# Kernel optimization log

Hardware: AMD Instinct MI355X
Metric: run time of the kernel (lower is better)

## Reference

```python
"""One layer of a hybrid bidirectional encoder trunk applied to two request batches
with the same parameter arrays.

Layer (pre-norm, plain residuals):
  xn = RMSNorm(x)
  [q|k|v|u|Bg|Cg|gate_logits] = xn @ w_in                (one combined projection)
  a  = 2-D neighbourhood attention(q, k, v) over the token grid (8 heads x 64)
  c  = Bg * conv3_depthwise(Cg * u)                        (short gated conv, 512 ch)
  g_a, g_c = sigmoid(gate_logits + b_gate)                 (per-channel, D_MODEL wide)
  x  = x + (g_a * (a @ w_attn_branch) + g_c * (c @ w_conv_branch)) @ w_out
  x  = x + SwiGLU(RMSNorm(x))
y = RMSNorm_final(x)

Inputs : x_prompt (BATCH, SEQ, D_MODEL), x_sample (DEC_BATCH, DEC_SEQ, D_MODEL), weights.
Outputs: (y_prompt (BATCH, SEQ, D_MODEL), y_sample (DEC_BATCH, DEC_SEQ, D_MODEL)).
"""
import jax, jax.numpy as jnp
from jax import lax
import numpy as np

D_MODEL = 1024
BATCH = 8
SEQ = 8192
DEPTH = 1
DEC_BATCH = 2
DEC_SEQ = 8192

GRID_W = 64
N_HEADS = 8
HEAD_DIM = 64
D_ATTN = N_HEADS * HEAD_DIM
D_CONV = 512
CONV_W = 3
WIN_ROWS_MAX = 8
WIN_COLS = 16
COL_BLOCK = 16
KEY_COL_BLOCK = COL_BLOCK + WIN_COLS
N_COL_BLOCKS = GRID_W // COL_BLOCK
N_BRANCHES = 2
D_IN_PROJ = 3 * D_ATTN + 3 * D_CONV + N_BRANCHES * D_MODEL
D_FF = ((8 * D_MODEL + 3 * 256 - 1) // (3 * 256)) * 256
RMS_EPS = 1e-6
NEG_INF = -1e30


def rms_norm(x, g):
    xf = x.astype(jnp.float32)
    y = xf * lax.rsqrt(jnp.mean(xf * xf, axis=-1, keepdims=True) + RMS_EPS)
    return (y * g.astype(jnp.float32)).astype(x.dtype)


def neighbourhood_attention(q, k, v, rpb):
    """q, k, v: (B, L, D_ATTN); rpb: (N_HEADS, 2*WIN_ROWS_MAX-1, 2*WIN_COLS-1).
    Each query attends to the clamped min(8, ROWS) x 16 window of grid neighbours.
    Keys/values are gathered per query grid row: the row band via dynamic_slice,
    then a 32-column key block per 16-column query block, masked to the exact window."""
    bsz, seq_len, _ = q.shape
    rows = seq_len // GRID_W
    wr = min(WIN_ROWS_MAX, rows)
    qg = q.reshape(bsz, rows, N_COL_BLOCKS, COL_BLOCK, N_HEADS, HEAD_DIM)
    kg = k.reshape(bsz, rows, GRID_W, N_HEADS, HEAD_DIM)
    vg = v.reshape(bsz, rows, GRID_W, N_HEADS, HEAD_DIM)

    j = np.arange(N_COL_BLOCKS)
    kcol = np.clip(j * COL_BLOCK - WIN_COLS // 2, 0, GRID_W - KEY_COL_BLOCK)[:, None] + np.arange(KEY_COL_BLOCK)[None, :]
    qcol = j[:, None] * COL_BLOCK + np.arange(COL_BLOCK)[None, :]
    cstart = np.clip(qcol - WIN_COLS // 2, 0, GRID_W - WIN_COLS)
    valid = (kcol[:, None, :] >= cstart[:, :, None]) & (kcol[:, None, :] < cstart[:, :, None] + WIN_COLS)
    col_idx = np.clip(kcol[:, None, :] - qcol[:, :, None] + WIN_COLS - 1, 0, 2 * WIN_COLS - 2)
    valid = jnp.asarray(valid)
    rpb_cols = rpb[:, :, col_idx]
    scale = HEAD_DIM ** -0.5

    def row_step(r):
        rs = jnp.clip(r - wr // 2, 0, rows - wr)
        qb = lax.dynamic_index_in_dim(qg, r, axis=1, keepdims=False)
        kr = lax.dynamic_slice_in_dim(kg, rs, wr, axis=1)
        vr = lax.dynamic_slice_in_dim(vg, rs, wr, axis=1)
        kb = kr[:, :, kcol]
        vb = vr[:, :, kcol]
        s = jnp.einsum('bjqhd,bwjkhd->bhjqwk', qb, kb).astype(jnp.float32) * scale
        ri = rs + jnp.arange(wr) - r + (WIN_ROWS_MAX - 1)
        bias = jnp.take(rpb_cols, ri, axis=1).transpose(0, 2, 3, 1, 4)
        s = s + bias[None].astype(jnp.float32)
        s = jnp.where(valid[None, None, :, :, None, :], s, NEG_INF)
        sh = s.shape
        p = jax.nn.softmax(s.reshape(sh[:4] + (wr * KEY_COL_BLOCK,)), axis=-1).reshape(sh)
        return jnp.einsum('bhjqwk,bwjkhd->bjqhd', p.astype(v.dtype), vb)

    out = lax.map(row_step, jnp.arange(rows))
    return out.transpose(1, 0, 2, 3, 4, 5).reshape(bsz, seq_len, D_ATTN)


def short_conv(z, w):
    """Centred depthwise width-3 convolution over positions. z: (B, L, C), w: (3, C)."""
    zp = jnp.pad(z, ((0, 0), (1, 1), (0, 0)))
    return zp[:, :-2] * w[0] + zp[:, 1:-1] * w[1] + zp[:, 2:] * w[2]


def mixer(xn, w_in, b_gate, rpb, conv_w, w_attn_branch, w_conv_branch, w_out):
    proj = jnp.einsum('bld,de->ble', xn, w_in)
    splits = np.cumsum([D_ATTN, D_ATTN, D_ATTN, D_CONV, D_CONV, D_CONV])
    q, k, v, u, bg, cg, gl = jnp.split(proj, splits, axis=-1)
    a = neighbourhood_attention(q, k, v, rpb)
    c = bg * short_conv(cg * u, conv_w)
    gates = jax.nn.sigmoid(gl + b_gate)
    g_a, g_c = jnp.split(gates, 2, axis=-1)
    merged = g_a * jnp.einsum('ble,ed->bld', a, w_attn_branch) + g_c * jnp.einsum('ble,ed->bld', c, w_conv_branch)
    return jnp.einsum('bld,de->ble', merged, w_out)


def swiglu(xn, w_ffn_in, w_ffn_down):
    h = jnp.einsum('bld,df->blf', xn, w_ffn_in)
    gate, up = jnp.split(h, 2, axis=-1)
    return jnp.einsum('blf,fd->bld', jax.nn.silu(gate) * up, w_ffn_down)


def trunk(x, norm_mix_g, w_in, b_gate, rpb, conv_w, w_attn_branch, w_conv_branch, w_out,
          norm_ffn_g, w_ffn_in, w_ffn_down, norm_final_g):
    for i in range(DEPTH):
        x = x + mixer(rms_norm(x, norm_mix_g[i]), w_in[i], b_gate[i], rpb[i], conv_w[i],
                      w_attn_branch[i], w_conv_branch[i], w_out[i])
        x = x + swiglu(rms_norm(x, norm_ffn_g[i]), w_ffn_in[i], w_ffn_down[i])
    return rms_norm(x, norm_final_g)


def setup_inputs(seed: int = 0) -> dict:
    key = jax.random.key(seed)
    ks = jax.random.split(key, 16)
    f32 = jnp.float32
    n = lambda k, shape, s: jax.random.normal(k, shape, f32) * s
    return {
        "x_prompt": n(ks[0], (BATCH, SEQ, D_MODEL), 1.0),
        "x_sample": n(ks[1], (DEC_BATCH, DEC_SEQ, D_MODEL), 1.0),
        "norm_mix_g": 1.0 + n(ks[2], (DEPTH, D_MODEL), 0.02),
        "w_in": n(ks[3], (DEPTH, D_MODEL, D_IN_PROJ), D_MODEL ** -0.5),
        "b_gate": n(ks[4], (DEPTH, N_BRANCHES * D_MODEL), 0.02),
        "rpb": n(ks[5], (DEPTH, N_HEADS, 2 * WIN_ROWS_MAX - 1, 2 * WIN_COLS - 1), 0.5),
        "conv_w": n(ks[6], (DEPTH, CONV_W, D_CONV), CONV_W ** -0.5),
        "w_attn_branch": n(ks[7], (DEPTH, D_ATTN, D_MODEL), D_ATTN ** -0.5),
        "w_conv_branch": n(ks[8], (DEPTH, D_CONV, D_MODEL), D_CONV ** -0.5),
        "w_out": n(ks[9], (DEPTH, D_MODEL, D_MODEL), D_MODEL ** -0.5),
        "norm_ffn_g": 1.0 + n(ks[10], (DEPTH, D_MODEL), 0.02),
        "w_ffn_in": n(ks[11], (DEPTH, D_MODEL, 2 * D_FF), D_MODEL ** -0.5),
        "w_ffn_down": n(ks[12], (DEPTH, D_FF, D_MODEL), D_FF ** -0.5),
        "norm_final_g": 1.0 + n(ks[13], (D_MODEL,), 0.02),
    }


def reference(x_prompt, x_sample, norm_mix_g, w_in, b_gate, rpb, conv_w, w_attn_branch,
              w_conv_branch, w_out, norm_ffn_g, w_ffn_in, w_ffn_down, norm_final_g):
    y_prompt = trunk(x_prompt, norm_mix_g, w_in, b_gate, rpb, conv_w, w_attn_branch, w_conv_branch,
                     w_out, norm_ffn_g, w_ffn_in, w_ffn_down, norm_final_g)
    y_sample = trunk(x_sample, norm_mix_g, w_in, b_gate, rpb, conv_w, w_attn_branch, w_conv_branch,
                     w_out, norm_ffn_g, w_ffn_in, w_ffn_down, norm_final_g)
    return (y_prompt, y_sample)
```

## Files before the change

### kernel.hip

```cpp
#include <hip/hip_runtime.h>
#include <hip/hip_cooperative_groups.h>
#include <cstdio>
#include <cstdint>
namespace cg = cooperative_groups;

#define DI __device__ __forceinline__
#define LAS __attribute__((address_space(3)))
typedef unsigned short bf16_t;
typedef short bf16x8 __attribute__((ext_vector_type(8)));
typedef short s16x4 __attribute__((ext_vector_type(4)));
typedef float f32x4 __attribute__((ext_vector_type(4)));
typedef float f32x2 __attribute__((ext_vector_type(2)));
typedef unsigned u32x4 __attribute__((ext_vector_type(4)));
typedef unsigned u32x2 __attribute__((ext_vector_type(2)));
typedef __bf16 bf16x2n __attribute__((ext_vector_type(2)));

constexpr int M = 81920, MP = 65536, D = 1024, DA = 512, DFF = 2816, SEQ = 8192;
constexpr int NIN = 5120, NMAIN = 4608;
constexpr float RMS_EPS = 1e-6f, LOG2E = 1.4426950408889634f;
constexpr float QSCALE = 0.125f * LOG2E;
constexpr size_t MiB = 1u << 20;
constexpr size_t WS_WIN = 1 * MiB, WS_WA = 11 * MiB, WS_WC = 12 * MiB, WS_WOUT = 13 * MiB, WS_WFI = 15 * MiB, WS_WFD = 26 * MiB;
constexpr size_t WS_RSQ1 = 32 * MiB, WS_RSQ2 = 38 * MiB;
constexpr size_t WS_G = 44 * MiB, WS_Q = 364 * MiB, WS_K = 444 * MiB, WS_VT = 524 * MiB, WS_UBC = 604 * MiB, WS_XN = 844 * MiB;
constexpr size_t WS_AC = WS_XN, WS_MG = WS_Q, WS_X1B = WS_VT, WS_ACT = WS_G, WS_END = 1004 * MiB;
constexpr int LDS_BYTES = 135168;

DI unsigned pk2(float lo, float hi) { f32x2 v = {lo, hi}; return __builtin_bit_cast(unsigned, __builtin_convertvector(v, bf16x2n)); }
DI float bf_lo(unsigned w) { return __uint_as_float(w << 16); }
DI float bf_hi(unsigned w) { return __uint_as_float(w & 0xffff0000u); }
DI float fast_sigmoid(float v) { return __builtin_amdgcn_rcpf(1.0f + __builtin_amdgcn_exp2f(-v * LOG2E)); }

namespace pg8 {
constexpr int BM = 256, BK = 64, HALF = 128, HTB = HALF * BK * 2, STAGE_BYTES = 8 * HTB, NXCD = 8, WGM = 8;
DI int lds_byte(int r, int c) { const int st = (r >> 4) * 2 + (c >> 5), rr = r & 15, cc = c & 31, ob = rr * 64 + cc * 2; return st * 1024 + (ob ^ (((ob >> 9) & 1) << 5)); }
DI void stage_rc(int b, int& R, int& C) { const int st = b / 1024, sb = b % 1024, swz = sb ^ (((sb >> 9) & 1) << 5); R = (st >> 1) * 16 + swz / 64; C = (st & 1) * 32 + (swz % 64) / 2; }
DI int perm32(int rho) { const int n = rho >> 4, i = rho & 15; return 8 * (i >> 2) + 4 * n + (i & 3); }

struct Unit { int pm, pn; };
struct Gemm { const bf16_t* A; const bf16_t* Bt; int M, N, K, lda; };

struct StaticOrder {
    int nM, nN, nwg, G, c;
    DI void init(int M_, int N_, int G_, int c_) { nM = M_ / BM; nN = N_ / BM; nwg = nM * nN; G = G_; c = c_; }
    DI bool next(int i, Unit& u) const {
        const long L = (long)i * G + c; if (L >= nwg) return false;
        int wgid = (int)L; { const int q = nwg / NXCD, r = nwg % NXCD, xcd = wgid % NXCD, off = wgid / NXCD; wgid = (xcd < r ? xcd * (q + 1) : r * (q + 1) + (xcd - r) * q) + off; }
        const int nig = WGM * nN, gid = wgid / nig, fm = gid * WGM, gsz = (nM - fm) < WGM ? (nM - fm) : WGM;
        u.pm = fm + ((wgid % nig) % gsz); u.pn = (wgid % nig) / gsz; return true;
    }
};

template <class Epi, class Sched, bool ALIGN_EPI>
DI void gemm_phase(LAS unsigned char* lds, const Gemm g, const Sched& S, const Epi& E) {
    const int tid = threadIdx.x, wid = __builtin_amdgcn_readfirstlane(tid >> 6), lane = tid & 63, wr = wid >> 2, wc = wid & 3, fr = lane & 15, fq = lane >> 4;
    const int K = g.K, nt = K / BK, lda = g.lda;
    unsigned voffA[2], voffB[2];
#pragma unroll
    for (int i = 0; i < 2; ++i) { int R, C; stage_rc(tid * 16 + i * 8192, R, C); const int Rb = Epi::PERM ? ((R & ~31) + perm32(R & 31)) : R;
        voffA[i] = (unsigned)(R * lda + C) * 2u; voffB[i] = (unsigned)(Rb * K + C) * 2u; }
    const size_t kstep = (size_t)(BK * 2);
    const size_t hstepA = (size_t)HALF * lda * 2, hstepB = (size_t)HALF * K * 2;
    const size_t tstepA = 2 * hstepA, tstepB = 2 * hstepB;
    const unsigned ldsw = (unsigned)wid * 1024u;
    const int aoff = lds_byte(wr * 64 + fr, fq * 8), boff = lds_byte(wc * 32 + fr, fq * 8);
#define PG8_SA(b, h) (((b) * 2 + (h)) * HTB)
#define PG8_SB(b, h) ((4 + (b) * 2 + (h)) * HTB)
#define PG8_STAGE(bufoff, gbase, voff) do { _Pragma("unroll") for (int _i = 0; _i < 2; ++_i) \
        __builtin_amdgcn_global_load_lds((const unsigned*)((const char*)(gbase) + (voff)[_i]), (LAS unsigned*)(lds + (bufoff) + ldsw + _i * 8192), 16, 0, 0); } while (0)
#define PG8_LDA(dst, b, h) do { _Pragma("unroll") for (int m = 0; m < 4; ++m) _Pragma("unroll") for (int k = 0; k < 2; ++k) dst[m][k] = *(const LAS bf16x8*)(lds + PG8_SA(b, h) + aoff + m * 2048 + k * 1024); } while (0)
#define PG8_LDB(dst, b, h) do { _Pragma("unroll") for (int n = 0; n < 2; ++n) _Pragma("unroll") for (int k = 0; k < 2; ++k) dst[n][k] = *(const LAS bf16x8*)(lds + PG8_SB(b, h) + boff + n * 2048 + k * 1024); } while (0)
#define PG8_MMA(ai, bj, At, Bt) do { __builtin_amdgcn_s_setprio(1); _Pragma("unroll") for (int m = 0; m < 4; ++m) _Pragma("unroll") for (int n = 0; n < 2; ++n) _Pragma("unroll") for (int k = 0; k < 2; ++k) \
        acc[ai][bj][m][n] = __builtin_amdgcn_mfma_f32_16x16x32_bf16(Bt[n][k], At[m][k], acc[ai][bj][m][n], 0, 0, 0); __builtin_amdgcn_s_setprio(0); } while (0)
#define PG8_WAIT_V(n) asm volatile("s_waitcnt vmcnt(" #n ")" ::: "memory")
#define PG8_WAIT_L(n) asm volatile("s_waitcnt lgkmcnt(" #n ")" ::: "memory")
#define PG8_BAR __builtin_amdgcn_s_barrier()
#define PG8_SCHED __builtin_amdgcn_sched_barrier(0)
    Unit cur, nxt; int ui = 0;
    if (!S.next(0, cur)) return;
    f32x4 acc[2][2][4][2];
#pragma unroll
    for (int a = 0; a < 2; ++a)
#pragma unroll
        for (int b = 0; b < 2; ++b)
#pragma unroll
            for (int m = 0; m < 4; ++m)
#pragma unroll
                for (int n = 0; n < 2; ++n) acc[a][b][m][n] = (f32x4){0.f, 0.f, 0.f, 0.f};
    bf16x8 At[4][2], B0[2][2], B1[2][2];
    const char* cA = (const char*)g.A + (size_t)cur.pm * tstepA; const char* cB = (const char*)g.Bt + (size_t)cur.pn * tstepB;
    PG8_STAGE(PG8_SB(0, 0), cB, voffB); PG8_STAGE(PG8_SB(0, 1), cB + hstepB, voffB); PG8_STAGE(PG8_SA(0, 0), cA, voffA); PG8_STAGE(PG8_SA(0, 1), cA + hstepA, voffA);
    if (wr == 1) PG8_BAR;
    PG8_WAIT_V(2); PG8_BAR;
    PG8_STAGE(PG8_SB(1, 0), cB + kstep, voffB); PG8_STAGE(PG8_SA(1, 0), cA + kstep, voffA); PG8_STAGE(PG8_SB(1, 1), cB + hstepB + kstep, voffB);
    PG8_WAIT_V(6); PG8_BAR;
    for (;;) {
        const bool has_next = S.next(ui + 1, nxt);
        const char* nA = has_next ? (const char*)g.A + (size_t)nxt.pm * tstepA : cA; const char* nB = has_next ? (const char*)g.Bt + (size_t)nxt.pn * tstepB : cB;
        for (int t = 0; t < nt; t += 2) {
            const bool last = (t == nt - 2);
            const char* a1 = cA + (size_t)(t + 1) * kstep;
            const char* a2 = last ? nA : cA + (size_t)(t + 2) * kstep; const char* b2 = last ? nB : cB + (size_t)(t + 2) * kstep;
            const char* a3 = a2 + kstep; const char* b3 = b2 + kstep;
            PG8_LDB(B0, 0, 0); PG8_LDB(B1, 0, 1); PG8_SCHED; PG8_LDA(At, 0, 0); PG8_STAGE(PG8_SA(1, 1), a1 + hstepA, voffA);
            PG8_WAIT_V(8); PG8_WAIT_L(0); PG8_BAR; PG8_MMA(0, 0, At, B0); PG8_MMA(0, 1, At, B1); PG8_BAR; PG8_SCHED;
            PG8_LDA(At, 0, 1); PG8_STAGE(PG8_SB(0, 0), b2, voffB); PG8_STAGE(PG8_SB(0, 1), b2 + hstepB, voffB); PG8_STAGE(PG8_SA(0, 0), a2, voffA);
            PG8_WAIT_V(8); PG8_WAIT_L(0); PG8_BAR; PG8_MMA(1, 0, At, B0); PG8_MMA(1, 1, At, B1); PG8_BAR; PG8_SCHED;
            PG8_LDB(B0, 1, 0); PG8_LDB(B1, 1, 1); PG8_SCHED; PG8_LDA(At, 1, 0); PG8_STAGE(PG8_SA(0, 1), a2 + hstepA, voffA);
            PG8_WAIT_V(8); PG8_WAIT_L(0); PG8_BAR; PG8_MMA(0, 0, At, B0); PG8_MMA(0, 1, At, B1); PG8_BAR; PG8_SCHED;
// ... 144 lines not shown
        for (int ai = 0; ai < 2; ++ai)
#pragma unroll
            for (int m = 0; m < 4; ++m) pr[ai][m] = *(const f32x4*)(RSQ + (size_t)(row0 + ai * 128 + m * 16) * 16 + 4 * fq);
#pragma unroll
        for (int ai = 0; ai < 2; ++ai)
#pragma unroll
            for (int m = 0; m < 4; ++m) { const size_t row = (size_t)(row0 + ai * 128 + m * 16);
                const f32x4 q = pr[ai][m];
                float s = (q[0] + q[1]) + (q[2] + q[3]); s += __shfl_xor(s, 16); s += __shfl_xor(s, 32);
                const float rs = 1.0f / sqrtf(s * (1.0f / 1024.0f) + RMS_EPS);
                float o[8];
#pragma unroll
                for (int n = 0; n < 2; ++n)
#pragma unroll
                    for (int e = 0; e < 4; ++e) { const float gt = acc[ai][0][m][n][e] * rs, up = acc[ai][1][m][n][e] * rs; o[4 * n + e] = gt * fast_sigmoid(gt) * up; }
                u32x4 w; w.x = pk2(o[0], o[1]); w.y = pk2(o[2], o[3]); w.z = pk2(o[4], o[5]); w.w = pk2(o[6], o[7]);
                *(u32x4*)(ACT + row * DFF + c0) = w; }
    }
};

DI float wave_sum(float v) {
#pragma unroll
    for (int o = 1; o < 64; o <<= 1) v += __shfl_xor(v, o);
    return v;
}
DI void transpose_item(const float* W, int K, int N, int srccol0, const float* ks, bf16_t* WT, int dstrow0, int kb, LAS float* scr, int lane) {
    const int k0 = 64 * kb;
#pragma unroll 8
    for (int i = 0; i < 32; ++i) { const int kk = 2 * i + (lane >> 5); float v = W[(size_t)(k0 + kk) * N + srccol0 + (lane & 31)]; if (ks) v *= ks[k0 + kk]; scr[kk * 33 + (lane & 31)] = v; }
    asm volatile("s_waitcnt lgkmcnt(0)" ::: "memory");
    const int c = lane & 7;
#pragma unroll
    for (int j = 0; j < 4; ++j) { const int n = (lane >> 3) + 8 * j; const LAS float* s = scr + (8 * c) * 33 + n;
        u32x4 o; o.x = pk2(s[0 * 33], s[1 * 33]); o.y = pk2(s[2 * 33], s[3 * 33]); o.z = pk2(s[4 * 33], s[5 * 33]); o.w = pk2(s[6 * 33], s[7 * 33]);
        *(u32x4*)(WT + (size_t)(dstrow0 + n) * K + k0 + 8 * c) = o; }
    asm volatile("s_waitcnt lgkmcnt(0)" ::: "memory");
}

struct Params { const float* in[14]; float* out; unsigned char* ws; int ph_lo, ph_hi; };

DI void p0_prologue(const Params& p, LAS unsigned char* lds, int gw, int NGW, int wave, int lane) {
    unsigned char* ws = p.ws;
    LAS float* scr = (LAS float*)(lds + wave * 16384);
    const float *w_in = p.in[3], *wa = p.in[7], *wc = p.in[8], *wout = p.in[9], *gffn = p.in[10], *wfi = p.in[11], *wfd = p.in[12];
    constexpr int I_IN = 16 * (NIN / 32), I_A = 8 * 32, I_C = 8 * 32, I_O = 16 * 32, I_FI = 16 * (2 * DFF / 32), I_FD = (DFF / 64) * 32;
    constexpr int NITEMS = I_IN + I_A + I_C + I_O + I_FI + I_FD;
    for (int it = gw; it < NITEMS; it += NGW) {
        int r = it;
        if (r < I_IN) { const int nblk = NIN / 32, kb = r / nblk, n0 = 32 * (r % nblk);
            const int src = n0 < 1024 ? n0 : (n0 < NMAIN ? n0 + 512 : n0 - NMAIN + 1024);
            transpose_item(w_in, D, NIN, src, nullptr, (bf16_t*)(ws + WS_WIN), n0, kb, scr, lane); continue; } r -= I_IN;
        if (r < I_A) { transpose_item(wa, DA, D, 32 * (r % 32), nullptr, (bf16_t*)(ws + WS_WA), 32 * (r % 32), r / 32, scr, lane); continue; } r -= I_A;
        if (r < I_C) { transpose_item(wc, DA, D, 32 * (r % 32), nullptr, (bf16_t*)(ws + WS_WC), 32 * (r % 32), r / 32, scr, lane); continue; } r -= I_C;
        if (r < I_O) { transpose_item(wout, D, D, 32 * (r % 32), nullptr, (bf16_t*)(ws + WS_WOUT), 32 * (r % 32), r / 32, scr, lane); continue; } r -= I_O;
        if (r < I_FI) { const int nblk = 2 * DFF / 32, kb = r / nblk, n0 = 32 * (r % nblk);
            const int pn = n0 >> 8, within = n0 & 255, src = (within >> 7) * DFF + 128 * pn + (within & 127);
            transpose_item(wfi, D, 2 * DFF, src, gffn, (bf16_t*)(ws + WS_WFI), n0, kb, scr, lane); continue; } r -= I_FI;
        transpose_item(wfd, DFF, D, 32 * (r % 32), nullptr, (bf16_t*)(ws + WS_WFD), 32 * (r % 32), r / 32, scr, lane);
    }
    const float* gm = p.in[2];
    bf16_t* XN = (bf16_t*)(ws + WS_XN);
    f32x4 gv[4];
#pragma unroll
    for (int j = 0; j < 4; ++j) gv[j] = *((const f32x4*)gm + lane + 64 * j);
    for (int row = 2 * gw; row < M; row += 2 * NGW) {
        const float* xrow = row < MP ? p.in[0] + (size_t)row * D : p.in[1] + (size_t)(row - MP) * D;
        const f32x4* xr = (const f32x4*)xrow + lane;
        f32x4 v[2][4]; float s0 = 0.f, s1 = 0.f;
#pragma unroll
        for (int j = 0; j < 4; ++j) { v[0][j] = xr[64 * j]; v[1][j] = xr[256 + 64 * j]; }
#pragma unroll
        for (int j = 0; j < 4; ++j) { s0 += (v[0][j][0] * v[0][j][0] + v[0][j][1] * v[0][j][1]) + (v[0][j][2] * v[0][j][2] + v[0][j][3] * v[0][j][3]);
                                      s1 += (v[1][j][0] * v[1][j][0] + v[1][j][1] * v[1][j][1]) + (v[1][j][2] * v[1][j][2] + v[1][j][3] * v[1][j][3]); }
        const float rs0 = 1.0f / sqrtf(wave_sum(s0) * (1.0f / D) + RMS_EPS), rs1 = 1.0f / sqrtf(wave_sum(s1) * (1.0f / D) + RMS_EPS);
        u32x2* o8 = (u32x2*)(XN + (size_t)row * D) + lane;
#pragma unroll
        for (int j = 0; j < 4; ++j) { const f32x4 y0 = v[0][j] * rs0 * gv[j], y1 = v[1][j] * rs1 * gv[j];
            u32x2 w0, w1; w0.x = pk2(y0[0], y0[1]); w0.y = pk2(y0[2], y0[3]); w1.x = pk2(y1[0], y1[1]); w1.y = pk2(y1[2], y1[3]);
            o8[64 * j] = w0; o8[256 + 64 * j] = w1; }
    }
}

constexpr int TAB_PAD = 64;
DI void p2_attention(const Params& p, LAS unsigned char* lds, int tid, int wave, int lane, int G, int bx) {
    unsigned char* ws = p.ws;
    const bf16_t* Q = (const bf16_t*)(ws + WS_Q); const bf16_t* Kb = (const bf16_t*)(ws + WS_K); const bf16_t* VT = (const bf16_t*)(ws + WS_VT);
    bf16_t* AC = (bf16_t*)(ws + WS_AC);
    const float* rpb = p.in[5];
    LAS float* tab = (LAS float*)lds + TAB_PAD;
    for (int i = tid; i < 8 * 15 * 32 + 2 * TAB_PAD; i += 512) { const int k = i - TAB_PAD; float v = 0.f;
        if (k >= 0 && k < 8 * 15 * 32) { const int h = k / 480, rem = k % 480, ri = rem >> 5, ci = rem & 31; if (ci < 31) v = rpb[(h * 15 + ri) * 31 + ci] * LOG2E; }
        ((LAS float*)lds)[i] = v; }
    __syncthreads();
    const int qi = lane & 15, mq = lane >> 4;
    constexpr int NUNITS = 10 * 8 * 16;
    const int per = (NUNITS + G - 1) / G;
    const int j = wave & 3;
    const int kcol0 = j == 0 ? 0 : (j == 1 ? 8 : (j == 2 ? 24 : 32));
    const int qcol = 16 * j + qi;
    int cstart = qcol - 8; cstart = cstart < 0 ? 0 : (cstart > 48 ? 48 : cstart);
    const int t0 = kcol0 + 4 * mq - cstart;
    bool v0[4];
#pragma unroll
    for (int e = 0; e < 4; ++e) v0[e] = (t0 + e >= 0);
    const int cidx0 = kcol0 + 4 * mq - qcol + 15;
    for (int un = bx * per; un < (bx + 1) * per && un < NUNITS; ++un) {
        const int bh = un >> 4, band = un & 15, b = bh >> 3, h = bh & 7;
        for (int it = 0; it < 4; ++it) {
            const int r = band * 8 + it * 2 + (wave >> 2);
            int rs = r - 4; rs = rs < 0 ? 0 : (rs > 120 ? 120 : rs);
            const size_t qtok = (size_t)b * SEQ + r * 64 + qcol;
            bf16x8 qf[2];
#pragma unroll
            for (int ks = 0; ks < 2; ++ks) qf[ks] = *(const bf16x8*)(Q + qtok * 512 + h * 64 + ks * 32 + mq * 8);
            f32x4 s[8][2];
#pragma unroll
            for (int w = 0; w < 8; ++w) {
                const size_t ktok = (size_t)b * SEQ + (rs + w) * 64 + kcol0 + qi;
#pragma unroll
                for (int cb = 0; cb < 2; ++cb) {
                    const bf16_t* kp = Kb + (ktok + 16 * cb) * 512 + h * 64 + mq * 8;
                    const bf16x8 k0 = *(const bf16x8*)kp, k1 = *(const bf16x8*)(kp + 32);
                    f32x4 a = __builtin_amdgcn_mfma_f32_16x16x32_bf16(k0, qf[0], (f32x4){0.f, 0.f, 0.f, 0.f}, 0, 0, 0);
                    s[w][cb] = __builtin_amdgcn_mfma_f32_16x16x32_bf16(k1, qf[1], a, 0, 0, 0);
                }
            }
            const LAS float* tb = tab + h * 480 + (rs - r + 7) * 32 + cidx0;
            float mx = -1e30f;
#pragma unroll
            for (int w = 0; w < 8; ++w)
#pragma unroll
                for (int cb = 0; cb < 2; ++cb)
#pragma unroll
                    for (int e = 0; e < 4; ++e) { const bool ok = cb == 0 ? v0[e] : !v0[e];
                        const float x = ok ? s[w][cb][e] + tb[32 * w + 16 * cb + e] : -1e30f; s[w][cb][e] = x; mx = fmaxf(mx, x); }
            mx = fmaxf(mx, __shfl_xor(mx, 16)); mx = fmaxf(mx, __shfl_xor(mx, 32));
            float sum = 0.f;
#pragma unroll
            for (int w = 0; w < 8; ++w)
#pragma unroll
                for (int cb = 0; cb < 2; ++cb)
#pragma unroll
                    for (int e = 0; e < 4; ++e) { const float pe = __builtin_amdgcn_exp2f(s[w][cb][e] - mx); s[w][cb][e] = pe; sum += pe; }
            sum += __shfl_xor(sum, 16); sum += __shfl_xor(sum, 32);
            const float inv = 1.0f / sum;
            f32x4 o[4];
#pragma unroll
            for (int db = 0; db < 4; ++db) o[db] = (f32x4){0.f, 0.f, 0.f, 0.f};
            const bf16_t* vbase = VT + ((size_t)(b * 8 + h) * 128 + rs) * 4096 + qi * 64 + kcol0 + 4 * mq;
#pragma unroll
            for (int w = 0; w < 8; ++w) {
                u32x4 pw; pw.x = pk2(s[w][0][0], s[w][0][1]); pw.y = pk2(s[w][0][2], s[w][0][3]); pw.z = pk2(s[w][1][0], s[w][1][1]); pw.w = pk2(s[w][1][2], s[w][1][3]);
                const bf16x8 pf = __builtin_bit_cast(bf16x8, pw);
#pragma unroll
                for (int db = 0; db < 4; ++db) {
                    const bf16_t* vp = vbase + (size_t)w * 4096 + db * 16 * 64;
                    const u32x2 lo = *(const u32x2*)vp, hi = *(const u32x2*)(vp + 16);
                    u32x4 vw; vw.x = lo.x; vw.y = lo.y; vw.z = hi.x; vw.w = hi.y;
                    o[db] = __builtin_amdgcn_mfma_f32_16x16x32_bf16(__builtin_bit_cast(bf16x8, vw), pf, o[db], 0, 0, 0);
                }
            }
#pragma unroll
            for (int db = 0; db < 4; ++db) { const f32x4 y = o[db] * inv; u32x2 w; w.x = pk2(y[0], y[1]); w.y = pk2(y[2], y[3]);
                *(u32x2*)(AC + qtok * 1024 + h * 64 + db * 16 + 4 * mq) = w; }
        }
    }
}
DI void p2_conv(const Params& p, int gtid, int nthreads) {
    unsigned char* ws = p.ws;
    const bf16_t* UBC = (const bf16_t*)(ws + WS_UBC); bf16_t* AC = (bf16_t*)(ws + WS_AC);
    const float* cw = p.in[6];
    for (int idx = gtid; idx < M * 64; idx += nthreads) {
        const int tok = idx >> 6, c8 = (idx & 63) * 8, t = tok & (SEQ - 1);
        const bf16_t* rp = UBC + (size_t)tok * 1536 + c8;
        const u32x4 zero = {0u, 0u, 0u, 0u};
        const u32x4 u1 = *(const u32x4*)rp, g1 = *(const u32x4*)(rp + 1024), bg = *(const u32x4*)(rp + 512);
        const u32x4 u0 = t > 0 ? *(const u32x4*)(rp - 1536) : zero, g0 = t > 0 ? *(const u32x4*)(rp - 1536 + 1024) : zero;
        const u32x4 u2 = t < SEQ - 1 ? *(const u32x4*)(rp + 1536) : zero, g2 = t < SEQ - 1 ? *(const u32x4*)(rp + 1536 + 1024) : zero;
        const f32x4 w0a = *(const f32x4*)(cw + c8), w0b = *(const f32x4*)(cw + c8 + 4), w1a = *(const f32x4*)(cw + 512 + c8), w1b = *(const f32x4*)(cw + 512 + c8 + 4),
                    w2a = *(const f32x4*)(cw + 1024 + c8), w2b = *(const f32x4*)(cw + 1024 + c8 + 4);
        float o[8];
#pragma unroll
        for (int e = 0; e < 4; ++e) {
            const float wl0 = e < 2 ? w0a[2 * e] : w0b[2 * e - 4], wh0 = e < 2 ? w0a[2 * e + 1] : w0b[2 * e - 3];
            const float wl1 = e < 2 ? w1a[2 * e] : w1b[2 * e - 4], wh1 = e < 2 ? w1a[2 * e + 1] : w1b[2 * e - 3];
            const float wl2 = e < 2 ? w2a[2 * e] : w2b[2 * e - 4], wh2 = e < 2 ? w2a[2 * e + 1] : w2b[2 * e - 3];
            o[2 * e]     = bf_lo(bg[e]) * (wl0 * bf_lo(u0[e]) * bf_lo(g0[e]) + wl1 * bf_lo(u1[e]) * bf_lo(g1[e]) + wl2 * bf_lo(u2[e]) * bf_lo(g2[e]));
            o[2 * e + 1] = bf_hi(bg[e]) * (wh0 * bf_hi(u0[e]) * bf_hi(g0[e]) + wh1 * bf_hi(u1[e]) * bf_hi(g1[e]) + wh2 * bf_hi(u2[e]) * bf_hi(g2[e]));
        }
        u32x4 w; w.x = pk2(o[0], o[1]); w.y = pk2(o[2], o[3]); w.z = pk2(o[4], o[5]); w.w = pk2(o[6], o[7]);
        *(u32x4*)(AC + (size_t)tok * 1024 + 512 + c8) = w;
    }
}

DI void p7_final(const Params& p, int gw, int NGW, int lane) {
    const float* RSQ = (const float*)(p.ws + WS_RSQ2); const float* gf = p.in[13];
    f32x4 gv[4];
#pragma unroll
    for (int j = 0; j < 4; ++j) gv[j] = *((const f32x4*)gf + lane + 64 * j);
    for (int row = 2 * gw; row < M; row += 2 * NGW) {
        float s = lane < 32 ? RSQ[(size_t)row * 16 + lane] : 0.f;
#pragma unroll
        for (int o = 1; o < 16; o <<= 1) s += __shfl_xor(s, o);
        const float sa = __shfl(s, 0), sb = __shfl(s, 16);
        const float rs0 = 1.0f / sqrtf(sa * (1.0f / D) + RMS_EPS), rs1 = 1.0f / sqrtf(sb * (1.0f / D) + RMS_EPS);
        f32x4* xr = (f32x4*)(p.out + (size_t)row * D) + lane;
        f32x4 v[2][4];
#pragma unroll
        for (int j = 0; j < 4; ++j) { v[0][j] = xr[64 * j]; v[1][j] = xr[256 + 64 * j]; }
#pragma unroll
        for (int j = 0; j < 4; ++j) { xr[64 * j] = v[0][j] * rs0 * gv[j]; xr[256 + 64 * j] = v[1][j] * rs1 * gv[j]; }
    }
}


#define XB_TMO      128
#define XB_XCNT(j)  (256  + 64 * (j))
#define XB_XSUB(j)  (1280 + 64 * (j))
#define XB_XGEN(j)  (2304 + 64 * (j))
#define XB_TOP      3328
#define XB_TOPGEN   3392
#define XCD_BAR_WORDS 3456
#define XB_SPIN_CAP (1u << 18)
DI unsigned xb_ld(unsigned* p)              { return __hip_atomic_load(p, __ATOMIC_RELAXED, __HIP_MEMORY_SCOPE_AGENT); }
DI unsigned xb_add(unsigned* p, unsigned v) { return __hip_atomic_fetch_add(p, v, __ATOMIC_RELAXED, __HIP_MEMORY_SCOPE_AGENT); }
DI unsigned xb_xcc_id() { return (unsigned)__builtin_amdgcn_s_getreg((3 << 11) | 20) & 0xFu; }
#define XB_SPIN(cond, bar) do { unsigned _sp = 0; while (cond) { __builtin_amdgcn_s_sleep(1); \
    if ((++_sp & 255u) == 0u) { if (xb_ld(&(bar)[XB_TMO])) break; if (_sp > XB_SPIN_CAP) { atomicAdd(&(bar)[XB_TMO], 1u); break; } } } } while (0)
struct XcdBarrier { unsigned* bar; unsigned x; volatile LAS unsigned* st; };
DI XcdBarrier xcd_barrier_post(unsigned* bar, volatile LAS unsigned* st) {
    XcdBarrier b; b.bar = bar; b.x = xb_xcc_id(); b.st = st;
    if (threadIdx.x == 0) (void)xb_add(&bar[XB_XCNT(b.x)], 1u);
    return b;
}
DI void xcd_barrier_complete(unsigned* bar, unsigned x, unsigned& nloc, unsigned& nx) {
    const unsigned G = gridDim.x * gridDim.y * gridDim.z;
    unsigned sum, cnt, mine, sp = 0u;
    for (;;) {
        sum = 0u; cnt = 0u; mine = 0u;
#pragma unroll
        for (unsigned j = 0; j < 16; ++j) { const unsigned c = xb_ld(&bar[XB_XCNT(j)]); sum += c; cnt += (c > 0u) ? 1u : 0u; mine = (j == x) ? c : mine; }
        if (sum == G) break;
        __builtin_amdgcn_s_sleep(1);
        if ((++sp & 255u) == 0u) { if (xb_ld(&bar[XB_TMO])) break; if (sp > XB_SPIN_CAP) { atomicAdd(&bar[XB_TMO], 1u); break; } }
    }
    nloc = mine > 0u ? mine : 1u; nx = cnt > 0u ? cnt : 1u;
}
DI void xcd_barrier(const XcdBarrier& b) {
    asm volatile("s_waitcnt vmcnt(0)" ::: "memory");
    __syncthreads();
    if (threadIdx.x == 0) {
        unsigned* bar = b.bar;
        __builtin_amdgcn_s_waitcnt(0);
        unsigned nloc = b.st[0], nx = b.st[1];
        if (nloc == 0u) { xcd_barrier_complete(bar, b.x, nloc, nx); b.st[0] = nloc; b.st[1] = nx; }
        const unsigned old = xb_add(&bar[XB_XSUB(b.x)], 1u);
        const unsigned gen = old / nloc;
        if (old + 1u == (gen + 1u) * nloc) {
            __builtin_amdgcn_fence(__ATOMIC_RELEASE, "agent");
            asm volatile("s_waitcnt vmcnt(0)" ::: "memory");
            const unsigned og = xb_add(&bar[XB_TOP], 1u);
            const unsigned tg = og / nx;
            if (og + 1u == (tg + 1u) * nx) xb_add(&bar[XB_TOPGEN], 1u);
            else XB_SPIN(xb_ld(&bar[XB_TOPGEN]) == tg, bar);
            __builtin_amdgcn_fence(__ATOMIC_ACQUIRE, "agent");
            xb_add(&bar[XB_XGEN(b.x)], 1u);
            asm volatile("s_waitcnt vmcnt(0)" ::: "memory");
        } else {
            XB_SPIN(xb_ld(&bar[XB_XGEN(b.x)]) == gen, bar);
            __builtin_amdgcn_fence(__ATOMIC_ACQUIRE, "agent");
            asm volatile("s_waitcnt vmcnt(0)" ::: "memory");
        }
    }
    __syncthreads();
}

__global__ void __launch_bounds__(512, 2) fwd_megakernel(Params p) {
    extern __shared__ __attribute__((aligned(16))) unsigned char lds_raw[];
    LAS unsigned char* lds = (LAS unsigned char*)lds_raw;
    cg::grid_group grid = cg::this_grid();
    const int tid = threadIdx.x, lane = tid & 63, wave = __builtin_amdgcn_readfirstlane(tid >> 6);
    const int G = gridDim.x, bx = blockIdx.x;
    const int gw = bx * 8 + wave, NGW = G * 8;
    unsigned char* ws = p.ws;
    const int lo = p.ph_lo, hi = p.ph_hi;
#define IN(k) (lo <= (k) && (k) < hi)
#define SEAM(k) do { if (IN(k) && IN((k) + 1)) { if ((k) == 0) grid.sync(); else xcd_barrier(xbar); } } while (0)
    volatile LAS unsigned* misc = (volatile LAS unsigned*)(lds + 131072);
    if (tid < 16) misc[tid] = 0u;
    __syncthreads();
    const XcdBarrier xbar = xcd_barrier_post((unsigned*)ws, misc + 8);
    bf16_t* XN = (bf16_t*)(ws + WS_XN); bf16_t* Wt_in = (bf16_t*)(ws + WS_WIN);

    if (IN(0)) { p0_prologue(p, lds, gw, NGW, wave, lane); }
    SEAM(0);
    if (IN(1)) {
        { pg8::Gemm g{XN, Wt_in, M, NMAIN, D, D}; pg8::StaticOrder S; S.init(M, NMAIN, G, bx);
          EpiProj E{(bf16_t*)(ws + WS_Q), (bf16_t*)(ws + WS_K), (bf16_t*)(ws + WS_UBC), (bf16_t*)(ws + WS_G), p.in[4]};
          pg8::gemm_phase<EpiProj, pg8::StaticOrder, true>(lds, g, S, E); }
        { pg8::Gemm g{Wt_in + (size_t)NMAIN * D, XN, DA, M, D, D}; pg8::StaticOrder S; S.init(DA, M, G, bx);
          EpiVT E{(bf16_t*)(ws + WS_VT)};
          pg8::gemm_phase<EpiVT, pg8::StaticOrder, true>(lds, g, S, E); }
    }
    SEAM(1);
    if (IN(2)) { p2_conv(p, bx * 512 + tid, G * 512); p2_attention(p, lds, tid, wave, lane, G, bx); __syncthreads(); }
    SEAM(2);
    if (IN(3)) {
        { pg8::Gemm g{(bf16_t*)(ws + WS_AC), (bf16_t*)(ws + WS_WA), M, D, DA, D}; pg8::StaticOrder S; S.init(M, D, G, bx);
          EpiBranch E{(bf16_t*)(ws + WS_MG), (const bf16_t*)(ws + WS_G), 0};
          pg8::gemm_phase<EpiBranch, pg8::StaticOrder, true>(lds, g, S, E); }
        { pg8::Gemm g{(bf16_t*)(ws + WS_AC) + DA, (bf16_t*)(ws + WS_WC), M, D, DA, D}; pg8::StaticOrder S; S.init(M, D, G, bx);
          EpiBranch E{(bf16_t*)(ws + WS_MG), (const bf16_t*)(ws + WS_G), 1};
          pg8::gemm_phase<EpiBranch, pg8::StaticOrder, true>(lds, g, S, E); }
    }
    SEAM(3);
    if (IN(4)) {
        pg8::Gemm g{(bf16_t*)(ws + WS_MG), (bf16_t*)(ws + WS_WOUT), M, D, D, D}; pg8::StaticOrder S; S.init(M, D, G, bx);
        EpiResid E{p.in[0], p.in[1], p.out, (bf16_t*)(ws + WS_X1B), (float*)(ws + WS_RSQ1), 0};
        pg8::gemm_phase<EpiResid, pg8::StaticOrder, true>(lds, g, S, E);
    }
    SEAM(4);
    if (IN(5)) {
        pg8::Gemm g{(bf16_t*)(ws + WS_X1B), (bf16_t*)(ws + WS_WFI), M, 2 * DFF, D, D}; pg8::StaticOrder S; S.init(M, 2 * DFF, G, bx);
        EpiFfnIn E{(bf16_t*)(ws + WS_ACT), (const float*)(ws + WS_RSQ1)};
        pg8::gemm_phase<EpiFfnIn, pg8::StaticOrder, true>(lds, g, S, E);
    }
    SEAM(5);
    if (IN(6)) {
        pg8::Gemm g{(bf16_t*)(ws + WS_ACT), (bf16_t*)(ws + WS_WFD), M, D, DFF, DFF}; pg8::StaticOrder S; S.init(M, D, G, bx);
        EpiResid E{nullptr, nullptr, p.out, nullptr, (float*)(ws + WS_RSQ2), 1};
        pg8::gemm_phase<EpiResid, pg8::StaticOrder, true>(lds, g, S, E);
    }
    SEAM(6);
    if (IN(7)) { p7_final(p, gw, NGW, lane); }
#undef IN
#undef SEAM
}

extern "C" void kernel_launch(void* const* d_in, const int* in_sizes, int n_in, void* d_out, int out_size, void* d_ws, size_t ws_size, hipStream_t stream) {
    static int grid_blocks = 0;
    if (grid_blocks == 0) {
        if (n_in != 14 || in_sizes[0] != MP * D || in_sizes[1] != (M - MP) * D || out_size != M * D || ws_size < WS_END) {
            fprintf(stderr, "kernel_launch: unexpected shapes / workspace (n_in %d, ws %zu); nothing launched\n", n_in, ws_size); grid_blocks = -1; return; }
        int dev = 0, cus = 0, per_cu = 0;
        (void)hipGetDevice(&dev);
        (void)hipDeviceGetAttribute(&cus, hipDeviceAttributeMultiprocessorCount, dev);
        (void)hipFuncSetAttribute((const void*)fwd_megakernel, hipFuncAttributeMaxDynamicSharedMemorySize, LDS_BYTES);
        (void)hipOccupancyMaxActiveBlocksPerMultiprocessor(&per_cu, (const void*)fwd_megakernel, 512, LDS_BYTES);
        (void)hipGetLastError();
        if (per_cu < 1) per_cu = 1;
        grid_blocks = cus * per_cu;
    }
    if (grid_blocks < 0) return;
    if (hipMemsetAsync(d_ws, 0, 16384, stream) != hipSuccess) { fprintf(stderr, "kernel_launch: memset of the barrier words failed\n"); return; }
    Params p{};
    for (int i = 0; i < 14; ++i) p.in[i] = (const float*)d_in[i];
    p.out = (float*)d_out; p.ws = (unsigned char*)d_ws; p.ph_lo = 0; p.ph_hi = 8;
    void* args[] = {&p};
    hipError_t e = hipLaunchCooperativeKernel((const void*)fwd_megakernel, dim3(grid_blocks), dim3(512), args, LDS_BYTES, stream);
    if (e != hipSuccess) fprintf(stderr, "cooperative launch failed: %s (grid %d)\n", hipGetErrorString(e), grid_blocks);
}
```

Baseline: 3.408 ms.

## Stage attention K/V rows in an LDS ring buffer and reuse conv inputs across tokens

Neighbourhood attention now stages the K and V^T rows for a 16-row band and half the column range into an 11-slot LDS ring. The next rows are prefetched into registers while the current rows are computed, so the overlapping windows of different query rows read from LDS instead of re-fetching from global memory. Work units are reorganised (band of 16 rows, two column halves), and the kernel's LDS allocation and control-word offset grow. The depthwise conv now handles 4 consecutive tokens per thread, reusing the neighbouring u*g products and hoisting the conv weights. The costs are extra __syncthreads per iteration, higher register pressure and larger LDS use, which could hurt occupancy.

```diff
diff --git a/kernel.hip b/kernel.hip
--- a/kernel.hip
+++ b/kernel.hip
@@ -24,7 +24,7 @@
 constexpr size_t WS_RSQ1 = 32 * MiB, WS_RSQ2 = 38 * MiB;
 constexpr size_t WS_G = 44 * MiB, WS_Q = 364 * MiB, WS_K = 444 * MiB, WS_VT = 524 * MiB, WS_UBC = 604 * MiB, WS_XN = 844 * MiB;
 constexpr size_t WS_AC = WS_XN, WS_MG = WS_Q, WS_X1B = WS_VT, WS_ACT = WS_G, WS_END = 1004 * MiB;
-constexpr int LDS_BYTES = 135168;
+constexpr int LDS_BYTES = 147456, MISC_OFF = 143360;
 
 DI unsigned pk2(float lo, float hi) { f32x2 v = {lo, hi}; return __builtin_bit_cast(unsigned, __builtin_convertvector(v, bf16x2n)); }
 DI float bf_lo(unsigned w) { return __uint_as_float(w << 16); }
@@ -335,9 +335,30 @@
 }
 
 constexpr int TAB_PAD = 64;
+constexpr int AT_RING_OFF = 16384, AT_SLOT_K = 40 * 144, AT_SLOT_V = 64 * 80, AT_SLOT = AT_SLOT_K + AT_SLOT_V, AT_NSLOT = 11;
+static_assert(AT_RING_OFF + AT_NSLOT * AT_SLOT <= 139264, "attention ring fits below the LDS control words");
+struct AtStage { const bf16_t* Kb; const bf16_t* VT; int b, h, cbase; };
+DI void at_chunk(const AtStage& st, int c, int a, const bf16_t*& g, unsigned& l) {
+    const int rowi = c / 640, cc = c - rowi * 640, row = a + rowi, slot = row % AT_NSLOT;
+    if (cc < 320) { const int col = cc >> 3, part = cc & 7;
+        g = st.Kb + ((size_t)st.b * SEQ + row * 64 + st.cbase + col) * 512 + st.h * 64 + part * 8; l = AT_RING_OFF + slot * AT_SLOT + col * 144 + part * 16; }
+    else { const int c2 = cc - 320, d = c2 / 5, part = c2 - d * 5;
+        g = st.VT + ((size_t)(st.b * 8 + st.h) * 128 + row) * 4096 + d * 64 + st.cbase + part * 8; l = AT_RING_OFF + slot * AT_SLOT + AT_SLOT_K + d * 80 + part * 16; }
+}
+template <int NB> DI void at_issue(const AtStage& st, int tid, int a, int n, u32x4 (&buf)[NB]) {
+    const int total = n * 640;
+#pragma unroll
+    for (int k = 0; k < NB; ++k) { const int c = tid + k * 512; if (c < total) { const bf16_t* g; unsigned l; at_chunk(st, c, a, g, l); buf[k] = *(const u32x4*)g; } }
+}
+template <int NB> DI void at_write(const AtStage& st, LAS unsigned char* lds, int tid, int a, int n, const u32x4 (&buf)[NB]) {
+    const int total = n * 640;
+#pragma unroll
+    for (int k = 0; k < NB; ++k) { const int c = tid + k * 512; if (c < total) { const bf16_t* g; unsigned l; at_chunk(st, c, a, g, l); *(LAS u32x4*)(lds + l) = buf[k]; } }
+}
+DI int clamp_i(int v, int lo, int hi) { return v < lo ? lo : (v > hi ? hi : v); }
 DI void p2_attention(const Params& p, LAS unsigned char* lds, int tid, int wave, int lane, int G, int bx) {
     unsigned char* ws = p.ws;
-    const bf16_t* Q = (const bf16_t*)(ws + WS_Q); const bf16_t* Kb = (const bf16_t*)(ws + WS_K); const bf16_t* VT = (const bf16_t*)(ws + WS_VT);
+    const bf16_t* Q = (const bf16_t*)(ws + WS_Q);
     bf16_t* AC = (bf16_t*)(ws + WS_AC);
     const float* rpb = p.in[5];
     LAS float* tab = (LAS float*)lds + TAB_PAD;
@@ -345,40 +366,52 @@
         if (k >= 0 && k < 8 * 15 * 32) { const int h = k / 480, rem = k % 480, ri = rem >> 5, ci = rem & 31; if (ci < 31) v = rpb[(h * 15 + ri) * 31 + ci] * LOG2E; }
         ((LAS float*)lds)[i] = v; }
     __syncthreads();
-    const int qi = lane & 15, mq = lane >> 4;
-    constexpr int NUNITS = 10 * 8 * 16;
+    const int qi = lane & 15, mq = lane >> 4, jj = wave & 1, rr = wave >> 1;
+    constexpr int NUNITS = 10 * 8 * 2 * 8;
     const int per = (NUNITS + G - 1) / G;
-    const int j = wave & 3;
-    const int kcol0 = j == 0 ? 0 : (j == 1 ? 8 : (j == 2 ? 24 : 32));
-    const int qcol = 16 * j + qi;
-    int cstart = qcol - 8; cstart = cstart < 0 ? 0 : (cstart > 48 ? 48 : cstart);
-    const int t0 = kcol0 + 4 * mq - cstart;
-    bool v0[4];
-#pragma unroll
-    for (int e = 0; e < 4; ++e) v0[e] = (t0 + e >= 0);
-    const int cidx0 = kcol0 + 4 * mq - qcol + 15;
     for (int un = bx * per; un < (bx + 1) * per && un < NUNITS; ++un) {
-        const int bh = un >> 4, band = un & 15, b = bh >> 3, h = bh & 7;
+        const int band = un & 7, ch = (un >> 3) & 1, bh = un >> 4, b = bh >> 3, h = bh & 7;
+        const int j = 2 * ch + jj, cbase = ch ? 24 : 0, kcol0 = cbase + 8 * jj, qcol = 16 * j + qi;
+        const int cstart = clamp_i(qcol - 8, 0, 48), t0 = kcol0 + 4 * mq - cstart, cidx0 = kcol0 + 4 * mq - qcol + 15;
+        bool v0[4];
+#pragma unroll
+        for (int e = 0; e < 4; ++e) v0[e] = (t0 + e >= 0);
+        AtStage st{(const bf16_t*)(ws + WS_K), (const bf16_t*)(ws + WS_VT), b, h, cbase};
+        const int r0 = band * 16;
+        int hi = clamp_i(r0 - 1, 0, 120) + 7;
+        bf16x8 qf[2];
+        { const int lo = clamp_i(r0 - 4, 0, 120);
+          for (int a = lo; a <= hi; a += 4) { const int n = hi - a + 1 < 4 ? hi - a + 1 : 4;
+              u32x4 buf[5]; at_issue<5>(st, tid, a, n, buf); at_write<5>(st, lds, tid, a, n, buf); }
+          const size_t qtok = (size_t)b * SEQ + (r0 + rr) * 64 + qcol;
+#pragma unroll
+          for (int ks = 0; ks < 2; ++ks) qf[ks] = *(const bf16x8*)(Q + qtok * 512 + h * 64 + ks * 32 + mq * 8); }
+        __syncthreads();
         for (int it = 0; it < 4; ++it) {
-            const int r = band * 8 + it * 2 + (wave >> 2);
-            int rs = r - 4; rs = rs < 0 ? 0 : (rs > 120 ? 120 : rs);
-            const size_t qtok = (size_t)b * SEQ + r * 64 + qcol;
-            bf16x8 qf[2];
-#pragma unroll
-            for (int ks = 0; ks < 2; ++ks) qf[ks] = *(const bf16x8*)(Q + qtok * 512 + h * 64 + ks * 32 + mq * 8);
+            const int r = r0 + 4 * it, q = r + rr;
+            u32x4 pf[5]; bf16x8 qn[2]; int nhi = hi;
+            if (it < 3) { nhi = clamp_i(r + 3, 0, 120) + 7;
+                at_issue<5>(st, tid, hi + 1, nhi - hi, pf);
+                const size_t qtn = (size_t)b * SEQ + (q + 4) * 64 + qcol;
+#pragma unroll
+                for (int ks = 0; ks < 2; ++ks) qn[ks] = *(const bf16x8*)(Q + qtn * 512 + h * 64 + ks * 32 + mq * 8); }
+            __builtin_amdgcn_sched_barrier(0);
+            const int rs = clamp_i(q - 4, 0, 120);
+            const size_t qtok = (size_t)b * SEQ + q * 64 + qcol;
             f32x4 s[8][2];
-#pragma unroll
-            for (int w = 0; w < 8; ++w) {
-                const size_t ktok = (size_t)b * SEQ + (rs + w) * 64 + kcol0 + qi;
+            { int slot = rs % AT_NSLOT;
+#pragma unroll
+              for (int w = 0; w < 8; ++w) {
+                const LAS unsigned char* kb = lds + AT_RING_OFF + slot * AT_SLOT + (8 * jj + qi) * 144 + mq * 16;
 #pragma unroll
                 for (int cb = 0; cb < 2; ++cb) {
-                    const bf16_t* kp = Kb + (ktok + 16 * cb) * 512 + h * 64 + mq * 8;
-                    const bf16x8 k0 = *(const bf16x8*)kp, k1 = *(const bf16x8*)(kp + 32);
+                    const bf16x8 k0 = *(const LAS bf16x8*)(kb + cb * 16 * 144), k1 = *(const LAS bf16x8*)(kb + cb * 16 * 144 + 64);
                     f32x4 a = __builtin_amdgcn_mfma_f32_16x16x32_bf16(k0, qf[0], (f32x4){0.f, 0.f, 0.f, 0.f}, 0, 0, 0);
                     s[w][cb] = __builtin_amdgcn_mfma_f32_16x16x32_bf16(k1, qf[1], a, 0, 0, 0);
                 }
-            }
-            const LAS float* tb = tab + h * 480 + (rs - r + 7) * 32 + cidx0;
+                slot = slot + 1 == AT_NSLOT ? 0 : slot + 1;
+              } }
+            const LAS float* tb = tab + h * 480 + (rs - q + 7) * 32 + cidx0;
             float mx = -1e30f;
 #pragma unroll
             for (int w = 0; w < 8; ++w)
@@ -400,22 +433,26 @@
             f32x4 o[4];
 #pragma unroll
             for (int db = 0; db < 4; ++db) o[db] = (f32x4){0.f, 0.f, 0.f, 0.f};
-            const bf16_t* vbase = VT + ((size_t)(b * 8 + h) * 128 + rs) * 4096 + qi * 64 + kcol0 + 4 * mq;
-#pragma unroll
-            for (int w = 0; w < 8; ++w) {
+            { int slot = rs % AT_NSLOT;
+#pragma unroll
+              for (int w = 0; w < 8; ++w) {
                 u32x4 pw; pw.x = pk2(s[w][0][0], s[w][0][1]); pw.y = pk2(s[w][0][2], s[w][0][3]); pw.z = pk2(s[w][1][0], s[w][1][1]); pw.w = pk2(s[w][1][2], s[w][1][3]);
-                const bf16x8 pf = __builtin_bit_cast(bf16x8, pw);
+                const bf16x8 pfr = __builtin_bit_cast(bf16x8, pw);
+                const LAS unsigned char* vb = lds + AT_RING_OFF + slot * AT_SLOT + AT_SLOT_K + qi * 80 + (8 * jj + 4 * mq) * 2;
 #pragma unroll
                 for (int db = 0; db < 4; ++db) {
-                    const bf16_t* vp = vbase + (size_t)w * 4096 + db * 16 * 64;
-                    const u32x2 lo = *(const u32x2*)vp, hi = *(const u32x2*)(vp + 16);
-                    u32x4 vw; vw.x = lo.x; vw.y = lo.y; vw.z = hi.x; vw.w = hi.y;
-                    o[db] = __builtin_amdgcn_mfma_f32_16x16x32_bf16(__builtin_bit_cast(bf16x8, vw), pf, o[db], 0, 0, 0);
+                    const u32x2 lo2 = *(const LAS u32x2*)(vb + db * 16 * 80), hi2 = *(const LAS u32x2*)(vb + db * 16 * 80 + 32);
+                    u32x4 vw; vw.x = lo2.x; vw.y = lo2.y; vw.z = hi2.x; vw.w = hi2.y;
+                    o[db] = __builtin_amdgcn_mfma_f32_16x16x32_bf16(__builtin_bit_cast(bf16x8, vw), pfr, o[db], 0, 0, 0);
                 }
-            }
-#pragma unroll
-            for (int db = 0; db < 4; ++db) { const f32x4 y = o[db] * inv; u32x2 w; w.x = pk2(y[0], y[1]); w.y = pk2(y[2], y[3]);
-                *(u32x2*)(AC + qtok * 1024 + h * 64 + db * 16 + 4 * mq) = w; }
+                slot = slot + 1 == AT_NSLOT ? 0 : slot + 1;
+              } }
+#pragma unroll
+            for (int db = 0; db < 4; ++db) { const f32x4 y = o[db] * inv; u32x2 w2; w2.x = pk2(y[0], y[1]); w2.y = pk2(y[2], y[3]);
+                *(u32x2*)(AC + qtok * 1024 + h * 64 + db * 16 + 4 * mq) = w2; }
+            __syncthreads();
+            if (it < 3) { at_write<5>(st, lds, tid, hi + 1, nhi - hi, pf); hi = nhi; qf[0] = qn[0]; qf[1] = qn[1]; }
+            __syncthreads();
         }
     }
 }
@@ -423,26 +460,35 @@
     unsigned char* ws = p.ws;
     const bf16_t* UBC = (const bf16_t*)(ws + WS_UBC); bf16_t* AC = (bf16_t*)(ws + WS_AC);
     const float* cw = p.in[6];
-    for (int idx = gtid; idx < M * 64; idx += nthreads) {
-        const int tok = idx >> 6, c8 = (idx & 63) * 8, t = tok & (SEQ - 1);
-        const bf16_t* rp = UBC + (size_t)tok * 1536 + c8;
+    const int c8 = (gtid & 63) * 8;
+    float wt[3][8];
+#pragma unroll
+    for (int k = 0; k < 3; ++k) { const f32x4 a = *(const f32x4*)(cw + k * 512 + c8), b = *(const f32x4*)(cw + k * 512 + c8 + 4);
+#pragma unroll
+        for (int e = 0; e < 4; ++e) { wt[k][e] = a[e]; wt[k][4 + e] = b[e]; } }
+    for (int idx = gtid; idx < (M / 4) * 64; idx += nthreads) {
+        const int run = idx >> 6, tok0 = run * 4, t = tok0 & (SEQ - 1);
+        const bf16_t* rp = UBC + (size_t)tok0 * 1536 + c8;
         const u32x4 zero = {0u, 0u, 0u, 0u};
-        const u32x4 u1 = *(const u32x4*)rp, g1 = *(const u32x4*)(rp + 1024), bg = *(const u32x4*)(rp + 512);
-        const u32x4 u0 = t > 0 ? *(const u32x4*)(rp - 1536) : zero, g0 = t > 0 ? *(const u32x4*)(rp - 1536 + 1024) : zero;
-        const u32x4 u2 = t < SEQ - 1 ? *(const u32x4*)(rp + 1536) : zero, g2 = t < SEQ - 1 ? *(const u32x4*)(rp + 1536 + 1024) : zero;
-        const f32x4 w0a = *(const f32x4*)(cw + c8), w0b = *(const f32x4*)(cw + c8 + 4), w1a = *(const f32x4*)(cw + 512 + c8), w1b = *(const f32x4*)(cw + 512 + c8 + 4),
-                    w2a = *(const f32x4*)(cw + 1024 + c8), w2b = *(const f32x4*)(cw + 1024 + c8 + 4);
-        float o[8];
-#pragma unroll
-        for (int e = 0; e < 4; ++e) {
-            const float wl0 = e < 2 ? w0a[2 * e] : w0b[2 * e - 4], wh0 = e < 2 ? w0a[2 * e + 1] : w0b[2 * e - 3];
-            const float wl1 = e < 2 ? w1a[2 * e] : w1b[2 * e - 4], wh1 = e < 2 ? w1a[2 * e + 1] : w1b[2 * e - 3];
-            const float wl2 = e < 2 ? w2a[2 * e] : w2b[2 * e - 4], wh2 = e < 2 ? w2a[2 * e + 1] : w2b[2 * e - 3];
-            o[2 * e]     = bf_lo(bg[e]) * (wl0 * bf_lo(u0[e]) * bf_lo(g0[e]) + wl1 * bf_lo(u1[e]) * bf_lo(g1[e]) + wl2 * bf_lo(u2[e]) * bf_lo(g2[e]));
-            o[2 * e + 1] = bf_hi(bg[e]) * (wh0 * bf_hi(u0[e]) * bf_hi(g0[e]) + wh1 * bf_hi(u1[e]) * bf_hi(g1[e]) + wh2 * bf_hi(u2[e]) * bf_hi(g2[e]));
-        }
-        u32x4 w; w.x = pk2(o[0], o[1]); w.y = pk2(o[2], o[3]); w.z = pk2(o[4], o[5]); w.w = pk2(o[6], o[7]);
-        *(u32x4*)(AC + (size_t)tok * 1024 + 512 + c8) = w;
+        u32x4 uu[6], gg[6], bg[4];
+#pragma unroll
+        for (int i = 0; i < 6; ++i) { const bool ok = !((i == 0 && t == 0) || (i == 5 && t == SEQ - 4));
+            uu[i] = ok ? *(const u32x4*)(rp + (ptrdiff_t)(i - 1) * 1536) : zero; gg[i] = ok ? *(const u32x4*)(rp + (ptrdiff_t)(i - 1) * 1536 + 1024) : zero; }
+#pragma unroll
+        for (int i = 0; i < 4; ++i) bg[i] = *(const u32x4*)(rp + (size_t)i * 1536 + 512);
+        float z[6][8];
+#pragma unroll
+        for (int i = 0; i < 6; ++i)
+#pragma unroll
+            for (int e = 0; e < 4; ++e) { z[i][2 * e] = bf_lo(uu[i][e]) * bf_lo(gg[i][e]); z[i][2 * e + 1] = bf_hi(uu[i][e]) * bf_hi(gg[i][e]); }
+#pragma unroll
+        for (int i = 0; i < 4; ++i) { float o[8];
+#pragma unroll
+            for (int e = 0; e < 4; ++e) {
+                o[2 * e]     = bf_lo(bg[i][e]) * (wt[0][2 * e] * z[i][2 * e] + wt[1][2 * e] * z[i + 1][2 * e] + wt[2][2 * e] * z[i + 2][2 * e]);
+                o[2 * e + 1] = bf_hi(bg[i][e]) * (wt[0][2 * e + 1] * z[i][2 * e + 1] + wt[1][2 * e + 1] * z[i + 1][2 * e + 1] + wt[2][2 * e + 1] * z[i + 2][2 * e + 1]); }
+            u32x4 w; w.x = pk2(o[0], o[1]); w.y = pk2(o[2], o[3]); w.z = pk2(o[4], o[5]); w.w = pk2(o[6], o[7]);
+            *(u32x4*)(AC + (size_t)(tok0 + i) * 1024 + 512 + c8) = w; }
     }
 }
 
@@ -539,7 +585,7 @@
     const int lo = p.ph_lo, hi = p.ph_hi;
 #define IN(k) (lo <= (k) && (k) < hi)
 #define SEAM(k) do { if (IN(k) && IN((k) + 1)) { if ((k) == 0) grid.sync(); else xcd_barrier(xbar); } } while (0)
-    volatile LAS unsigned* misc = (volatile LAS unsigned*)(lds + 131072);
+    volatile LAS unsigned* misc = (volatile LAS unsigned*)(lds + MISC_OFF);
     if (tid < 16) misc[tid] = 0u;
     __syncthreads();
     const XcdBarrier xbar = xcd_barrier_post((unsigned*)ws, misc + 8);
```

New measurement: 3.095 ms. 9.2% less time.
